# Performance work log

Hardware: AMD Instinct MI355X
Metric: run time of the kernel (lower is better)

The kernel has to match this reference:

```python
import jax
import jax.numpy as jnp
from jax import lax

D_MODEL = 1024
BATCH = 4
SEQ = 8192
DEPTH = 2

GRID_W = 64
CTX_LEN = 256
N_MIXERS = 2
N_ATTN_LAYERS = (DEPTH + N_MIXERS - 1) // N_MIXERS
N_RWKV_LAYERS = DEPTH // N_MIXERS
N_MOD = 6
NORM_EPS = 1e-6

N_HEADS = 16
N_KV_HEADS = 4
HEAD_DIM = D_MODEL // N_HEADS
Q_DIM = N_HEADS * HEAD_DIM
KV_DIM = N_KV_HEADS * HEAD_DIM
ROPE_THETA = 10000.0
Q_BLOCK = 128

RWKV_HEAD = 64
RWKV_HEADS = D_MODEL // RWKV_HEAD
DECAY_LORA = 64
AAA_LORA = 64
GATE_LORA = 160
GN_EPS = 64e-5
N_DIRS = 2

D_FF = 2816
CONV_W = 3


def rms_norm(x):
    xf = x.astype(jnp.float32)
    return (xf * lax.rsqrt(jnp.mean(xf * xf, axis=-1, keepdims=True) + NORM_EPS)).astype(x.dtype)


def modulate(x, shift, scale):
    return rms_norm(x) * (1.0 + scale) + shift


def centred_shift(x):
    xp = jnp.pad(x, ((0, 0), (1, 1), (0, 0)))
    return 0.5 * (xp[:, :-2] + xp[:, 2:])


def centred_dwconv(x, w, b):
    t = x.shape[1]
    p = CONV_W // 2
    xp = jnp.pad(x, ((0, 0), (p, p), (0, 0)))
    return sum(w[j] * xp[:, j:j + t] for j in range(CONV_W)) + b


def axial_rope_tables(n_tokens):
    rows = n_tokens // GRID_W
    row = jnp.repeat(jnp.arange(rows, dtype=jnp.float32), GRID_W)
    col = jnp.tile(jnp.arange(GRID_W, dtype=jnp.float32), rows)
    n_freq = HEAD_DIM // 4
    inv_freq = ROPE_THETA ** (-jnp.arange(n_freq, dtype=jnp.float32) / n_freq)
    ang = jnp.concatenate([row[:, None] * inv_freq, col[:, None] * inv_freq], axis=-1)
    return jnp.cos(ang), jnp.sin(ang)


def apply_rope(x, cos, sin):
    xp = x.reshape(*x.shape[:-1], HEAD_DIM // 2, 2)
    x0, x1 = xp[..., 0], xp[..., 1]
    c = cos[None, :, None, :].astype(x.dtype)
    s = sin[None, :, None, :].astype(x.dtype)
    return jnp.stack([x0 * c - x1 * s, x0 * s + x1 * c], axis=-1).reshape(x.shape)


def gqa_attend(q, k, v):
    s = jnp.einsum('bqhgd,bkhd->bhgqk', q, k).astype(jnp.float32) * (HEAD_DIM ** -0.5)
    p = jax.nn.softmax(s, axis=-1).astype(v.dtype)
    return jnp.einsum('bhgqk,bkhd->bqhgd', p, v)


def attention_mixer(h_lat, h_ctx, w_qkv, q_gain, k_gain, w_o, cos, sin, need_ctx_out):
    n_group = N_HEADS // N_KV_HEADS

    def project(h):
        b, t, _ = h.shape
        q, k, v = jnp.split(h @ w_qkv, [Q_DIM, Q_DIM + KV_DIM], axis=-1)
        q = rms_norm(q.reshape(b, t, N_HEADS, HEAD_DIM)) * q_gain
        k = rms_norm(k.reshape(b, t, N_KV_HEADS, HEAD_DIM)) * k_gain
        return q, k, v.reshape(b, t, N_KV_HEADS, HEAD_DIM)

    q_l, k_l, v_l = project(h_lat)
    q_c, k_c, v_c = project(h_ctx)
    q_l = apply_rope(q_l, cos, sin)
    k_l = apply_rope(k_l, cos, sin)
    k_all = jnp.concatenate([k_c, k_l], axis=1)
    v_all = jnp.concatenate([v_c, v_l], axis=1)

    b, s, _ = h_lat.shape
    n_blk = s // Q_BLOCK
    q_blk = jnp.moveaxis(q_l.reshape(b, n_blk, Q_BLOCK, N_KV_HEADS, n_group, HEAD_DIM), 1, 0)
    o_l = lax.map(lambda qb: gqa_attend(qb, k_all, v_all), q_blk)
    o_l = jnp.moveaxis(o_l, 0, 1).reshape(b, s, Q_DIM) @ w_o

    o_c = None
    if need_ctx_out:
        c_len = h_ctx.shape[1]
        o_c = gqa_attend(q_c.reshape(b, c_len, N_KV_HEADS, n_group, HEAD_DIM), k_c, v_c)
        o_c = o_c.reshape(b, c_len, Q_DIM) @ w_o
    return o_l, o_c


def rwkv_heads(t):
    return t.reshape(t.shape[0], t.shape[1], RWKV_HEADS, RWKV_HEAD)


def l2_normalize(x):
    xf = x.astype(jnp.float32)
    return (xf / jnp.maximum(jnp.sqrt(jnp.sum(xf * xf, axis=-1, keepdims=True)), 1e-12)).astype(x.dtype)


def wkv7_scan(state0, decay, k, v, a, b, r, reverse):
    emit = r is not None
    seq = (decay, k, v, a, b) + ((r,) if emit else ())
    xs = tuple(jnp.moveaxis(t, 1, 0) for t in seq)

    def step(S, inp):
        d_t, k_t, v_t, a_t, b_t = inp[:5]
        sa = jnp.einsum('bhvk,bhk->bhv', S, a_t)
        S = S * d_t[:, :, None, :] + sa[..., None] * b_t[:, :, None, :] + v_t[..., None] * k_t[:, :, None, :]
        y = jnp.einsum('bhvk,bhk->bhv', S, inp[5]) if emit else None
        return S, y

    S, ys = lax.scan(step, state0, xs, reverse=reverse)
    return S, (jnp.moveaxis(ys, 0, 1) if emit else None)


def rwkv7_mixer(h_lat, h_ctx, mu, w_r, w_k, w_v, w_o, decay_w0, decay_w1, decay_w2,
                aaa_a0, aaa_a1, aaa_a2, gate_g1, gate_g2, k_k, k_a, r_k, gn_w, gn_b, need_ctx_out):
    def scan_inputs(h):
        xx = centred_shift(h) - h
        xw, xk, xv, xa = (h + xx * mu[i] for i in (1, 2, 3, 4))
        k = xk @ w_k
        v = rwkv_heads(xv @ w_v)
        kk = l2_normalize(rwkv_heads(k * k_k))
        dirs = []
        for d in range(N_DIRS):
            w_log = -jax.nn.softplus(-(decay_w0[d] + jnp.tanh(xw @ decay_w1[d]) @ decay_w2[d])) - 0.5
            a = jax.nn.sigmoid(aaa_a0[d] + (xa @ aaa_a1[d]) @ aaa_a2[d])
            decay = rwkv_heads(jnp.exp(-jnp.exp(w_log)))
            k_d = rwkv_heads(k * (1.0 + (a - 1.0) * k_a))
            dirs.append((decay, k_d, -kk, kk * rwkv_heads(a)))
        return xx, v, dirs

    def receptance(h, xx):
        return rwkv_heads((h + xx * mu[0]) @ w_r)

    def readout(h, xx, r, v, dirs, y):
        b, t, _ = h.shape
        mean = jnp.mean(y, axis=-1, keepdims=True)
        var = jnp.mean(jnp.square(y - mean), axis=-1, keepdims=True)
        y_n = ((y - mean) * lax.rsqrt(var + GN_EPS)).reshape(b, t, D_MODEL).astype(h.dtype) * gn_w + gn_b
        bonus = sum(jnp.sum(r * k_d * r_k, axis=-1, keepdims=True) for (_, k_d, _, _) in dirs) * v
        g = jax.nn.sigmoid((h + xx * mu[5]) @ gate_g1) @ gate_g2
        return ((y_n + bonus.reshape(b, t, D_MODEL)) * g) @ w_o

    b = h_lat.shape[0]
    xx_c, v_c, dirs_c = scan_inputs(h_ctx)
    xx_l, v_l, dirs_l = scan_inputs(h_lat)
    r_c = receptance(h_ctx, xx_c) if need_ctx_out else None
    r_l = receptance(h_lat, xx_l)
    state0 = jnp.zeros((b, RWKV_HEADS, RWKV_HEAD, RWKV_HEAD), jnp.float32)
    ys_l, ys_c = [], []
    for d in range(N_DIRS):
        reverse = d == 1
        dec_c, kd_c, a_c, b_c = dirs_c[d]
        s_ctx, y_c = wkv7_scan(state0, dec_c, kd_c, v_c, a_c, b_c, r_c, reverse)
        dec_l, kd_l, a_l, b_l = dirs_l[d]
        _, y_l = wkv7_scan(s_ctx, dec_l, kd_l, v_l, a_l, b_l, r_l, reverse)
        ys_l.append(y_l)
        ys_c.append(y_c)
    o_l = readout(h_lat, xx_l, r_l, v_l, dirs_l, sum(ys_l))
    o_c = readout(h_ctx, xx_c, r_c, v_c, dirs_c, sum(ys_c)) if need_ctx_out else None
    return o_l, o_c


def conv_ffn(h, w_up, conv_w, conv_b, w_down):
    u = centred_dwconv(h @ w_up, conv_w, conv_b)
    gate, val = jnp.split(u, 2, axis=-1)
    return (jax.nn.silu(gate) * val) @ w_down


def setup_inputs(seed: int = 0) -> dict:
    key = jax.random.key(seed)
    ks = iter(jax.random.split(key, 40))
    D = D_MODEL

    def nrm(shape, scale):
        return jax.random.normal(next(ks), shape, jnp.float32) * scale

    def gain(shape):
        return 1.0 + nrm(shape, 0.05)

    return {
        'x': nrm((BATCH, SEQ, D), 1.0),
        'c': nrm((BATCH, D), 1.0),
        'ctx': nrm((BATCH, CTX_LEN, D), 1.0),
        'c_ctx': nrm((D,), 1.0),
        'ada_w': nrm((DEPTH, D, N_MOD * D), 0.5 * D ** -0.5),
        'ada_b': nrm((DEPTH, N_MOD * D), 0.02),
        'attn_w_qkv': nrm((N_ATTN_LAYERS, D, Q_DIM + 2 * KV_DIM), D ** -0.5),
        'attn_q_gain': gain((N_ATTN_LAYERS, HEAD_DIM)),
        'attn_k_gain': gain((N_ATTN_LAYERS, HEAD_DIM)),
        'attn_w_o': nrm((N_ATTN_LAYERS, Q_DIM, D), Q_DIM ** -0.5),
        'rwkv_mu': jax.random.uniform(next(ks), (N_RWKV_LAYERS, 6, D), jnp.float32),
        'rwkv_w_r': nrm((N_RWKV_LAYERS, D, D), D ** -0.5),
        'rwkv_w_k': nrm((N_RWKV_LAYERS, D, D), D ** -0.5),
        'rwkv_w_v': nrm((N_RWKV_LAYERS, D, D), D ** -0.5),
        'rwkv_w_o': nrm((N_RWKV_LAYERS, D, D), D ** -0.5),
        'rwkv_decay_w0': jax.random.uniform(next(ks), (N_RWKV_LAYERS, N_DIRS, D), jnp.float32, minval=-7.0, maxval=-2.0),
        'rwkv_decay_w1': nrm((N_RWKV_LAYERS, N_DIRS, D, DECAY_LORA), D ** -0.5),
        'rwkv_decay_w2': nrm((N_RWKV_LAYERS, N_DIRS, DECAY_LORA, D), 0.1 * DECAY_LORA ** -0.5),
        'rwkv_aaa_a0': nrm((N_RWKV_LAYERS, N_DIRS, D), 0.1),
        'rwkv_aaa_a1': nrm((N_RWKV_LAYERS, N_DIRS, D, AAA_LORA), D ** -0.5),
        'rwkv_aaa_a2': nrm((N_RWKV_LAYERS, N_DIRS, AAA_LORA, D), 0.1 * AAA_LORA ** -0.5),
        'rwkv_gate_g1': nrm((N_RWKV_LAYERS, D, GATE_LORA), D ** -0.5),
        'rwkv_gate_g2': nrm((N_RWKV_LAYERS, GATE_LORA, D), GATE_LORA ** -0.5),
        'rwkv_k_k': 0.85 + nrm((N_RWKV_LAYERS, D), 0.05),
        'rwkv_k_a': gain((N_RWKV_LAYERS, D)),
        'rwkv_r_k': nrm((N_RWKV_LAYERS, RWKV_HEADS, RWKV_HEAD), 0.1),
        'rwkv_gn_w': gain((N_RWKV_LAYERS, D)),
        'rwkv_gn_b': nrm((N_RWKV_LAYERS, D), 0.02),
        'ffn_w_up': nrm((DEPTH, D, 2 * D_FF), D ** -0.5),
        'ffn_conv_w': nrm((DEPTH, CONV_W, 2 * D_FF), CONV_W ** -0.5),
        'ffn_conv_b': nrm((DEPTH, 2 * D_FF), 0.02),
        'ffn_w_down': nrm((DEPTH, D_FF, D), D_FF ** -0.5),
        'final_gain': gain((D,)),
    }


def reference(x, c, ctx, c_ctx, ada_w, ada_b, attn_w_qkv, attn_q_gain, attn_k_gain, attn_w_o,
              rwkv_mu, rwkv_w_r, rwkv_w_k, rwkv_w_v, rwkv_w_o, rwkv_decay_w0, rwkv_decay_w1, rwkv_decay_w2,
              rwkv_aaa_a0, rwkv_aaa_a1, rwkv_aaa_a2, rwkv_gate_g1, rwkv_gate_g2, rwkv_k_k, rwkv_k_a, rwkv_r_k,
              rwkv_gn_w, rwkv_gn_b, ffn_w_up, ffn_conv_w, ffn_conv_b, ffn_w_down, final_gain):
    cos, sin = axial_rope_tables(x.shape[1])
    x_lat, x_ctx = x, ctx
    for i in range(DEPTH):
        ctx_out = i < DEPTH - 1
        j = i // N_MIXERS
        mod_l = (jax.nn.silu(c) @ ada_w[i] + ada_b[i])[:, None, :]
        mod_c = (jax.nn.silu(c_ctx) @ ada_w[i] + ada_b[i])[None, None, :]
        sh1_l, sc1_l, g1_l, sh2_l, sc2_l, g2_l = jnp.split(mod_l, N_MOD, axis=-1)
        sh1_c, sc1_c, g1_c, sh2_c, sc2_c, g2_c = jnp.split(mod_c, N_MOD, axis=-1)
        h_l = modulate(x_lat, sh1_l, sc1_l)
        h_c = modulate(x_ctx, sh1_c, sc1_c)
        if i % N_MIXERS == 0:
            y_l, y_c = attention_mixer(h_l, h_c, attn_w_qkv[j], attn_q_gain[j], attn_k_gain[j], attn_w_o[j],
# ... rest of the reference not shown
```

## Files before the change

kernel.hip:

```cpp
#include <hip/hip_runtime.h>
#include <hip/hip_cooperative_groups.h>
#include <cstdio>
#include <cstdint>
namespace cg = cooperative_groups;

typedef unsigned short u16;
typedef _Float16 f16;
using bf16x8 = __attribute__((ext_vector_type(8))) short;
using f32x16 = __attribute__((ext_vector_type(16))) float;
using f32x4 = __attribute__((ext_vector_type(4))) float;
using u32x4 = __attribute__((ext_vector_type(4))) unsigned;
#define DI __device__ __forceinline__
DI u32x4 mk4(unsigned a, unsigned b, unsigned c, unsigned d) { u32x4 r; r[0] = a; r[1] = b; r[2] = c; r[3] = d; return r; }

constexpr int TL = 32768;
constexpr int TCX = 1024;
constexpr int MR = 33792;
constexpr int DM = 1024;
constexpr int DFF = 2816;
constexpr int NKEY = 8448;
constexpr int NPHASE = 18;

struct Params {
  const float *x, *c, *ctx, *c_ctx, *ada_w, *ada_b, *w_qkv, *q_gain, *k_gain, *w_o;
  const float *mu, *rw_r, *rw_k, *rw_v, *rw_o, *dw0, *dw1, *dw2, *a0, *a1, *a2, *g1, *g2, *k_k, *k_a, *r_k, *gn_w, *gn_b;
  const float *f_up, *f_cw, *f_cb, *f_down, *final_gain;
  float* out;
  u16 *qkv_t, *wo_t, *up_t, *down_t, *rr_t, *rk_t, *rv_t, *ro_t, *w1_t, *a1_t, *g1_t, *w2_t, *a2_t, *g2_t;
  float *modpart, *modv, *rope, *XC, *bonus;
  u16* zero;
  unsigned* bar;
  u16 *H, *XX, *Q, *QC, *Kb, *Vt, *ACT0, *ACT1;
  f16 *R16, *K16, *V16, *KK16, *Y0, *Y1;
  u16 *LW, *LA, *LG, *Z;
  int phase_lo, phase_hi;
};

typedef __bf16 bf16x2_t __attribute__((ext_vector_type(2)));
typedef float f32x2 __attribute__((ext_vector_type(2)));
DI unsigned pack2(float a, float b) { f32x2 f = {a, b}; return __builtin_bit_cast(unsigned, __builtin_convertvector(f, bf16x2_t)); }
DI u16 f2bf(float x) { return (u16)(pack2(x, 0.f) & 0xffffu); }
DI float bf2f(u16 h) { return __uint_as_float(((unsigned)h) << 16); }
DI float wave_sum(float v) {
#pragma unroll
  for (int o = 32; o > 0; o >>= 1) v += __shfl_xor(v, o, 64);
  return v;
}
template <int CTRL> DI float dpp_mov(float v) { return __builtin_bit_cast(float, __builtin_amdgcn_update_dpp(0, __builtin_bit_cast(int, v), CTRL, 0xF, 0xF, false)); }
DI float dpp_sum16(float v) {
  v += dpp_mov<0x128>(v);
  v += dpp_mov<0x124>(v);
  v += dpp_mov<0x122>(v);
  v += dpp_mov<0x121>(v);
  return v;
}
DI float sum32(float v) { v = dpp_sum16(v); v += __shfl_xor(v, 16, 64); return v; }
DI float sigmoidf_(float x) { return 1.f / (1.f + __expf(-x)); }
DI float sigmoid_fast(float x) { return __builtin_amdgcn_rcpf(1.f + __expf(-x)); }
DI int midx_of(int row) { return row < TL ? (row >> 13) : 4; }
DI float* resid_ptr(const Params& p, int row) { return row < TL ? p.out + (size_t)row * DM : p.XC + (size_t)(row - TL) * DM; }
DI const float* xin_ptr(const Params& p, int row) { return row < TL ? p.x + (size_t)row * DM : p.ctx + (size_t)(row - TL) * DM; }

DI void work_range(int total, int& g0, int& gend, int& step) {
  if ((gridDim.x & 7) == 0) {
    const int x = blockIdx.x & 7, li = blockIdx.x >> 3, nl = gridDim.x >> 3;
    const int lo = (int)(((long long)total * x) >> 3), hi = (int)(((long long)total * (x + 1)) >> 3);
    g0 = lo + li; gend = hi; step = nl;
  } else { g0 = blockIdx.x; gend = total; step = gridDim.x; }
}
DI void band_decode(int g, int MT, int NT, int& mt, int& nt) {
  const int per = 8 * NT;
  const int band = g / per, r = g - band * per;
  int hb = MT - band * 8; if (hb > 8) hb = 8;
  nt = r / hb; mt = band * 8 + (r - nt * hb);
}

template <class AF, class BF>
DI void gemm_mainloop(char* smem, int nparts, int kpart, AF arow, BF brow, f32x16 (&acc)[2][2]) {
  const int tid = threadIdx.x, lane = tid & 63, wave = tid >> 6;
  const int wm = wave >> 1, wn = wave & 1;
  const int lr = tid >> 3, lc = tid & 7;
#pragma unroll
  for (int i = 0; i < 2; ++i)
#pragma unroll
    for (int j = 0; j < 2; ++j)
#pragma unroll
      for (int e = 0; e < 16; ++e) acc[i][j][e] = 0.f;
  const int csrc = (lc ^ ((lr >> 1) & 7)) * 8;
  const u16* bp[4];
  const u16* ap[4];
#pragma unroll
  for (int q = 0; q < 4; ++q) { bp[q] = brow(lr + 32 * q) + csrc; ap[q] = arow(lr + 32 * q, 0) + csrc; }
  const int nk = kpart >> 6;
  const int total = nparts * nk;
  const int sw = (lane >> 1) & 7;
  const int hsel = lane >> 5;
  char* const wbase = smem + wave * 1024;
  auto stage = [&](int buf, int kk, int boff) {
#pragma unroll
    for (int q = 0; q < 4; ++q) {
      __builtin_amdgcn_global_load_lds((const unsigned*)(ap[q] + kk), (unsigned*)(wbase + buf * 32768 + q * 4096), 16, 0, 0);
      __builtin_amdgcn_global_load_lds((const unsigned*)(bp[q] + boff), (unsigned*)(wbase + buf * 32768 + 16384 + q * 4096), 16, 0, 0);
    }
  };
  __syncthreads();
  stage(0, 0, 0);
  asm volatile("s_waitcnt vmcnt(0)" ::: "memory");
  __syncthreads();
  int part = 0, kk = 0, buf = 0;
#pragma unroll 1
  for (int it = 0; it < total; ++it) {
    kk += 64;
    if (kk == kpart) {
      kk = 0; ++part;
// ... 476 lines not shown
    int rowbase, T, j;
    if (mt < 264) { rowbase = (mt / 66) * 8192; T = 8192; j = mt % 66; }
    else { const int m2 = mt - 264; rowbase = TL + (m2 / 3) * 256; T = 256; j = m2 % 3; }
    const int tb = j * 126 - 1;
    f32x16 acc[2][2];
    gemm_mainloop(smem, 1, 1024,
                  [&](int r, int) { const int t = tb + r; return (t >= 0 && t < T) ? (const u16*)(p.H + (size_t)(rowbase + t) * DM) : (const u16*)p.zero; },
                  [&](int c) { return up + (size_t)(c < 64 ? nt * 64 + c : 2816 + nt * 64 + (c - 64)) * 1024; }, acc);
    acc_to_lds(Cs, acc);
    const int c = tid & 63, rq = tid >> 6;
    const int n = nt * 64 + c;
    const float g0 = cw[n], g1 = cw[5632 + n], g2 = cw[2 * 5632 + n], gb = cb[n];
    const float v0 = cw[2816 + n], v1 = cw[5632 + 2816 + n], v2 = cw[2 * 5632 + 2816 + n], vb = cb[2816 + n];
    const int rs = 1 + rq * 32;
    int re = rs + 32; if (re > 127) re = 127;
    float gp = CS(rs - 1, c), gc = CS(rs, c), vp = CS(rs - 1, c + 64), vc = CS(rs, c + 64);
    for (int r = rs; r < re; ++r) {
      const float gn = CS(r + 1, c), vn = CS(r + 1, c + 64);
      const int t = tb + r;
      if (t < T) {
        const float g = g0 * gp + g1 * gc + g2 * gn + gb;
        const float v = v0 * vp + v1 * vc + v2 * vn + vb;
        const float a = g * __builtin_amdgcn_rcpf(1.f + __expf(-g)) * v;
        ACT[(size_t)(rowbase + t) * DFF + n] = f2bf(a);
      }
      gp = gc; gc = gn; vp = vc; vc = vn;
    }
  }
}

DI void phase_rwkv_gemms(const Params& p, char* smem) {
  float* Cs = (float*)smem;
  const int tid = threadIdx.x;
  int g0, gend, gstep; work_range(7312, g0, gend, gstep);
  for (int tile = g0; tile < gend; tile += gstep) {
    int job, mt, nt;
    const u16* Bt;
    if (tile < 2048) { job = 0; band_decode(tile, 256, 8, mt, nt); Bt = p.rr_t; }
    else if (tile < 4160) { job = 1; band_decode(tile - 2048, 264, 8, mt, nt); Bt = p.rk_t; }
    else if (tile < 6272) { job = 2; band_decode(tile - 4160, 264, 8, mt, nt); Bt = p.rv_t; }
    else if (tile < 6536) { job = 3; mt = tile - 6272; nt = 0; Bt = p.w1_t; }
    else if (tile < 6800) { job = 4; mt = tile - 6536; nt = 0; Bt = p.a1_t; }
    else { job = 5; band_decode(tile - 6800, 256, 2, mt, nt); Bt = p.g1_t; }
    const int m0 = mt * 128;
    f32x16 acc[2][2];
    gemm_mainloop(smem, 2, 1024,
                  [&](int r, int part) { return (const u16*)((part ? p.XX : p.H) + (size_t)(m0 + r) * DM); },
                  [&](int c) { return Bt + (size_t)(nt * 128 + c) * 2048; }, acc);
    if (job == 0) {
      epi_direct(acc, [&](int r, int c, float v) { p.R16[(size_t)(m0 + r) * DM + nt * 128 + c] = (f16)v; });
    } else if (job == 2) {
      epi_direct(acc, [&](int r, int c, float v) { p.V16[(size_t)(m0 + r) * DM + nt * 128 + c] = (f16)v; });
    } else if (job == 3) {
      epi_direct(acc, [&](int r, int c, float v) { p.LW[(size_t)(m0 + r) * 128 + c] = f2bf(tanhf(v)); });
    } else if (job == 4) {
      epi_direct(acc, [&](int r, int c, float v) { p.LA[(size_t)(m0 + r) * 128 + c] = f2bf(v); });
    } else if (job == 5) {
      epi_direct(acc, [&](int r, int c, float v) {
        const int col = nt * 128 + c;
        if (col < 192) p.LG[(size_t)(m0 + r) * 192 + col] = col < 160 ? f2bf(sigmoid_fast(v)) : (u16)0;
      });
    } else {
      acc_to_lds(Cs, acc);
      const int lane = tid & 63, wave = tid >> 6;
      const int col = nt * 128 + 2 * lane;
      const float kk0 = p.k_k[col], kk1 = p.k_k[col + 1];
#pragma unroll 4
      for (int rr = 0; rr < 32; ++rr) {
        const int r = wave * 32 + rr;
        const float2 v = *(const float2*)&CS(r, 2 * lane);
        const float a0 = v.x * kk0, a1 = v.y * kk1;
        float ss = a0 * a0 + a1 * a1;
        ss = sum32(ss);
        const float inv = 1.f / fmaxf(sqrtf(ss), 1e-12f);
        f16 k2[2], n2[2];
        k2[0] = (f16)v.x; k2[1] = (f16)v.y; n2[0] = (f16)(a0 * inv); n2[1] = (f16)(a1 * inv);
        *(unsigned*)(p.K16 + (size_t)(m0 + r) * DM + col) = *(const unsigned*)k2;
        *(unsigned*)(p.KK16 + (size_t)(m0 + r) * DM + col) = *(const unsigned*)n2;
      }
    }
  }
}

struct ScanLds {
  float dec[2][16][64], kd[2][16][64], nk[2][16][64], bb[2][16][64], rr[2][16][64];
  float vv[2][16][16];
  float yy[2][16][16];
  float bp[2][4][16];
};

template <int DIR, bool EMIT>
DI void scan_steps(const ScanLds& L, int bsel, int c0, int myrow, int l15, f32x2& Sa, f32x2& Sb, float& ykeep) {
  f32x4 d4[2], k4[2], n4[2], b4[2], r4[2];
  float vv[2];
  auto ld = [&](int slot, int s) {
    d4[slot] = *(const f32x4*)&L.dec[bsel][s][c0];
    k4[slot] = *(const f32x4*)&L.kd[bsel][s][c0];
    n4[slot] = *(const f32x4*)&L.nk[bsel][s][c0];
    b4[slot] = *(const f32x4*)&L.bb[bsel][s][c0];
    if (EMIT) r4[slot] = *(const f32x4*)&L.rr[bsel][s][c0];
    vv[slot] = L.vv[bsel][s][myrow];
  };
  ld(0, DIR ? 15 : 0);
#pragma unroll
  for (int ss = 0; ss < 16; ++ss) {
    const int s = DIR ? 15 - ss : ss;
    const int cur = ss & 1;
    if (ss + 1 < 16) ld(cur ^ 1, DIR ? 14 - ss : ss + 1);
    const f32x2 nlo = {n4[cur][0], n4[cur][1]}, nhi = {n4[cur][2], n4[cur][3]};
    const f32x2 dlo = {d4[cur][0], d4[cur][1]}, dhi = {d4[cur][2], d4[cur][3]};
    const f32x2 klo = {k4[cur][0], k4[cur][1]}, khi = {k4[cur][2], k4[cur][3]};
    const f32x2 blo = {b4[cur][0], b4[cur][1]}, bhi = {b4[cur][2], b4[cur][3]};
    f32x2 t = Sa * nlo + Sb * nhi;
    float sa = dpp_sum16(t[0] + t[1]);
    const f32x2 sa2 = {sa, sa}, v2 = {vv[cur], vv[cur]};
    Sa = Sa * dlo + (sa2 * blo + v2 * klo);
    Sb = Sb * dhi + (sa2 * bhi + v2 * khi);
    if (EMIT) {
      const f32x2 rlo = {r4[cur][0], r4[cur][1]}, rhi = {r4[cur][2], r4[cur][3]};
      const f32x2 u = Sa * rlo + Sb * rhi;
      const float y = dpp_sum16(u[0] + u[1]);
      ykeep = (l15 == s) ? y : ykeep;
    }
  }
}

template <int DIR>
DI void scan_item(const Params& p, ScanLds& L, int b, int h, int q) {
  constexpr int dir = DIR;
  const int tid = threadIdx.x, lane = tid & 63, wave = tid >> 6;
  const int l15 = lane & 15, l4 = lane >> 4;
  const int colw = h * 64 + wave * 16 + l15;
  const int chd = wave * 16 + l15;
  bf16x8 w2f[2], a2f[2];
#pragma unroll
  for (int ks = 0; ks < 2; ++ks) {
    w2f[ks] = *(const bf16x8*)(p.w2_t + ((size_t)(dir * 1024 + colw) * 64 + ks * 32 + l4 * 8));
    a2f[ks] = *(const bf16x8*)(p.a2_t + ((size_t)(dir * 1024 + colw) * 64 + ks * 32 + l4 * 8));
  }
  const float w0c = p.dw0[dir * 1024 + colw], a0c = p.a0[dir * 1024 + colw], kac = p.k_a[colw], rkc = p.r_k[colw];
  f32x2 Sa = {0.f, 0.f}, Sb = {0.f, 0.f};
  const int myrow = wave * 4 + l4;
  const int c0 = l15 * 4;
  bf16x8 lwf[2], laf[2];
  f16 kv[4], kkv[4], rv[4];
  f16 vvr;
  auto chunk_rowbase = [&](int c, bool& isctx) -> int {
    if (c < 16) { isctx = true; const int cc = dir ? 15 - c : c; return TL + b * 256 + cc * 16; }
    isctx = false; const int cc = dir ? 511 - (c - 16) : (c - 16); return b * 8192 + cc * 16;
  };
  auto stage_load = [&](int c) {
    bool isctx; const int rb = chunk_rowbase(c, isctx);
#pragma unroll
    for (int ks = 0; ks < 2; ++ks) {
      lwf[ks] = *(const bf16x8*)(p.LW + ((size_t)(rb + l15) * 128 + dir * 64 + ks * 32 + l4 * 8));
      laf[ks] = *(const bf16x8*)(p.LA + ((size_t)(rb + l15) * 128 + dir * 64 + ks * 32 + l4 * 8));
    }
#pragma unroll
    for (int i = 0; i < 4; ++i) {
      const size_t off = (size_t)(rb + l4 * 4 + i) * DM + colw;
      kv[i] = p.K16[off]; kkv[i] = p.KK16[off];
      rv[i] = isctx ? (f16)0.f : p.R16[off];
    }
    vvr = p.V16[(size_t)(rb + (tid >> 4)) * DM + h * 64 + q * 16 + (tid & 15)];
  };
  auto stage_compute = [&](int c) {
    const int bsel = c & 1;
    f32x4 wacc = {0.f, 0.f, 0.f, 0.f}, aacc = {0.f, 0.f, 0.f, 0.f};
    wacc = __builtin_amdgcn_mfma_f32_16x16x32_bf16(lwf[0], w2f[0], wacc, 0, 0, 0);
    wacc = __builtin_amdgcn_mfma_f32_16x16x32_bf16(lwf[1], w2f[1], wacc, 0, 0, 0);
    aacc = __builtin_amdgcn_mfma_f32_16x16x32_bf16(laf[0], a2f[0], aacc, 0, 0, 0);
    aacc = __builtin_amdgcn_mfma_f32_16x16x32_bf16(laf[1], a2f[1], aacc, 0, 0, 0);
    float bpart[4];
#pragma unroll
    for (int i = 0; i < 4; ++i) {
      const int s = l4 * 4 + i;
      const float sg = sigmoid_fast(w0c + wacc[i]);
      const float dec = __expf(-0.6065306597126334f * sg);
      const float a = sigmoid_fast(a0c + aacc[i]);
      const float k = (float)kv[i], kk = (float)kkv[i], r = (float)rv[i];
      const float kd = k * (1.f + (a - 1.f) * kac);
      L.dec[bsel][s][chd] = dec;
      L.kd[bsel][s][chd] = kd;
      L.nk[bsel][s][chd] = -kk;
      L.bb[bsel][s][chd] = kk * a;
      L.rr[bsel][s][chd] = r;
      if (q == 0) bpart[i] = dpp_sum16(r * kd * rkc);
    }
    if (q == 0 && l15 == 0) {
#pragma unroll
      for (int i = 0; i < 4; ++i) L.bp[bsel][wave][l4 * 4 + i] = bpart[i];
    }
    L.vv[bsel][tid >> 4][tid & 15] = (float)vvr;
  };
  auto write_bonus = [&](int c) {
    if (q == 0 && tid < 16) {
      bool isctx; const int rb = chunk_rowbase(c, isctx);
      const int b2 = c & 1;
      p.bonus[((size_t)dir * MR + rb + tid) * 16 + h] = L.bp[b2][0][tid] + L.bp[b2][1][tid] + L.bp[b2][2][tid] + L.bp[b2][3][tid];
    }
  };
  __syncthreads();
  stage_load(0);
  stage_compute(0);
  __syncthreads();
  write_bonus(0);
  const int NCH = 528;
  float ykeep = 0.f;
#pragma unroll 1
  for (int c = 0; c < 16; ++c) {
    stage_load(c + 1);
    scan_steps<DIR, false>(L, c & 1, c0, myrow, l15, Sa, Sb, ykeep);
    stage_compute(c + 1);
    __syncthreads();
    write_bonus(c + 1);
  }
#pragma unroll 1
  for (int c = 16; c < NCH; ++c) {
    const int bsel = c & 1;
    if (c + 1 < NCH) stage_load(c + 1);
    scan_steps<DIR, true>(L, bsel, c0, myrow, l15, Sa, Sb, ykeep);
    L.yy[bsel][l15][myrow] = ykeep;
    if (c + 1 < NCH) stage_compute(c + 1);
    __syncthreads();
    {
      bool isctx; const int rb = chunk_rowbase(c, isctx);
      f16* Y = dir ? p.Y1 : p.Y0;
      Y[(size_t)(rb + (tid >> 4)) * DM + h * 64 + q * 16 + (tid & 15)] = (f16)(L.yy[bsel][tid >> 4][tid & 15] * 0.0625f);
    }
    if (c + 1 < NCH) write_bonus(c + 1);
  }
}

DI void phase_scan(const Params& p, char* smem) {
  ScanLds& L = *(ScanLds*)smem;
  for (int item = blockIdx.x; item < 512; item += gridDim.x) {
    int sc, q;
    if (gridDim.x == 512) { const int xcd = item & 7, slot = item >> 3; sc = xcd * 16 + (slot >> 2); q = slot & 3; }
    else { sc = item >> 2; q = item & 3; }
    const int dir = sc & 1, bh = sc >> 1, b = bh >> 4, h = bh & 15;
    if (dir) scan_item<1>(p, L, b, h, q); else scan_item<0>(p, L, b, h, q);
  }
}

DI void phase_readout(const Params& p, char* smem) {
  float* Cs = (float*)smem;
  const int tid = threadIdx.x;
  int g0, gend, gstep; work_range(256 * 8, g0, gend, gstep);
  for (int tile = g0; tile < gend; tile += gstep) {
    int mt, nt; band_decode(tile, 256, 8, mt, nt);
    const int m0 = mt * 128;
    f32x16 acc[2][2];
    gemm_mainloop(smem, 1, 192,
                  [&](int r, int) { return (const u16*)(p.LG + (size_t)(m0 + r) * 192); },
                  [&](int c) { return (const u16*)(p.g2_t + (size_t)(nt * 128 + c) * 192); }, acc);
    acc_to_lds(Cs, acc);
    const int lane = tid & 63, wave = tid >> 6;
    const int head = nt * 2 + (lane >> 5);
    const int col = nt * 128 + 2 * lane;
    const float gw0 = p.gn_w[col], gw1 = p.gn_w[col + 1], gb0 = p.gn_b[col], gb1 = p.gn_b[col + 1];
#pragma unroll 2
    for (int rr = 0; rr < 32; ++rr) {
      const int r = wave * 32 + rr;
      const int row = m0 + r;
      const unsigned ua = *(const unsigned*)(p.Y0 + (size_t)row * DM + col), ub = *(const unsigned*)(p.Y1 + (size_t)row * DM + col);
      const unsigned uv = *(const unsigned*)(p.V16 + (size_t)row * DM + col);
      const f16* fa = (const f16*)&ua; const f16* fb = (const f16*)&ub; const f16* fv = (const f16*)&uv;
      const float y0 = ((float)fa[0] + (float)fb[0]) * 16.f, y1 = ((float)fa[1] + (float)fb[1]) * 16.f;
      float sm = y0 + y1;
      sm = sum32(sm);
      const float mean = sm * (1.f / 64.f);
      const float d0 = y0 - mean, d1 = y1 - mean;
      float vs = d0 * d0 + d1 * d1;
      vs = sum32(vs);
      const float rstd = rsqrtf(vs * (1.f / 64.f) + 64e-5f);
      const float bon = p.bonus[((size_t)0 * MR + row) * 16 + head] + p.bonus[((size_t)1 * MR + row) * 16 + head];
      const float2 g = *(const float2*)&CS(r, 2 * lane);
      const float z0 = (d0 * rstd * gw0 + gb0 + bon * (float)fv[0]) * g.x;
      const float z1 = (d1 * rstd * gw1 + gb1 + bon * (float)fv[1]) * g.y;
      *(unsigned*)(p.Z + (size_t)row * DM + col) = pack2(z0, z1);
    }
  }
}

DI void phase_final(const Params& p) {
  const int lane = threadIdx.x & 63;
  const int gw = blockIdx.x * 4 + (threadIdx.x >> 6), nw = gridDim.x * 4;
  for (int row = gw; row < TL; row += nw) {
    float* src = p.out + (size_t)row * DM;
    float4 v[4];
    float ss = 0.f;
#pragma unroll
    for (int i = 0; i < 4; ++i) {
      v[i] = *(const float4*)(src + i * 256 + lane * 4);
      ss += v[i].x * v[i].x + v[i].y * v[i].y + v[i].z * v[i].z + v[i].w * v[i].w;
    }
    ss = wave_sum(ss);
    const float rinv = rsqrtf(ss * (1.f / 1024.f) + 1e-6f);
#pragma unroll
    for (int i = 0; i < 4; ++i) {
      const float4 g = *(const float4*)(p.final_gain + i * 256 + lane * 4);
      float4 o;
      o.x = v[i].x * rinv * g.x; o.y = v[i].y * rinv * g.y; o.z = v[i].z * rinv * g.z; o.w = v[i].w * rinv * g.w;
      *(float4*)(src + i * 256 + lane * 4) = o;
    }
  }
}

#define XB_TMO      128
#define XB_XCNT(j)  (256  + 64 * (j))
#define XB_XSUB(j)  (1280 + 64 * (j))
#define XB_XGEN(j)  (2304 + 64 * (j))
#define XB_TOP      3328
#define XB_TOPGEN   3392
#define XB_SPIN_CAP (1u << 20)
DI unsigned xb_ld(unsigned* p) { return __hip_atomic_load(p, __ATOMIC_RELAXED, __HIP_MEMORY_SCOPE_AGENT); }
DI unsigned xb_add(unsigned* p, unsigned v) { return __hip_atomic_fetch_add(p, v, __ATOMIC_RELAXED, __HIP_MEMORY_SCOPE_AGENT); }
DI unsigned xb_xcc_id() { return (unsigned)__builtin_amdgcn_s_getreg((3 << 11) | 20) & 0xFu; }
#define XB_SPIN(cond, bar) do { unsigned _sp = 0; while (cond) { __builtin_amdgcn_s_sleep(1); \
    if ((++_sp & 255u) == 0u) { if (xb_ld(&(bar)[XB_TMO])) break; if (_sp > XB_SPIN_CAP) { atomicAdd(&(bar)[XB_TMO], 1u); break; } } } } while (0)
struct XbState { unsigned x, nloc, nx; };
DI void xb_census(unsigned* bar, unsigned x, unsigned& nloc, unsigned& nx) {
  const unsigned G = gridDim.x;
  unsigned sum, cnt, mine, sp = 0u;
  for (;;) {
    sum = 0u; cnt = 0u; mine = 0u;
#pragma unroll
    for (unsigned j = 0; j < 16; ++j) { const unsigned c = xb_ld(&bar[XB_XCNT(j)]); sum += c; cnt += (c > 0u) ? 1u : 0u; mine = (j == x) ? c : mine; }
    if (sum == G) break;
    __builtin_amdgcn_s_sleep(1);
    if ((++sp & 255u) == 0u) { if (xb_ld(&bar[XB_TMO])) break; if (sp > XB_SPIN_CAP) { atomicAdd(&bar[XB_TMO], 1u); break; } }
  }
  nloc = mine > 0u ? mine : 1u; nx = cnt > 0u ? cnt : 1u;
}
DI void grid_barrier(unsigned* bar, XbState& st) {
  asm volatile("s_waitcnt vmcnt(0)" ::: "memory");
  __syncthreads();
  if (threadIdx.x == 0) {
    __builtin_amdgcn_s_waitcnt(0);
    if (st.nloc == 0u) xb_census(bar, st.x, st.nloc, st.nx);
    const unsigned nloc = st.nloc, nx = st.nx;
    const unsigned old = xb_add(&bar[XB_XSUB(st.x)], 1u);
    const unsigned gen = old / nloc;
    if (old + 1u == (gen + 1u) * nloc) {
      __builtin_amdgcn_fence(__ATOMIC_RELEASE, "agent");
      asm volatile("s_waitcnt vmcnt(0)" ::: "memory");
      const unsigned og = xb_add(&bar[XB_TOP], 1u);
      const unsigned tg = og / nx;
      if (og + 1u == (tg + 1u) * nx) xb_add(&bar[XB_TOPGEN], 1u);
      else XB_SPIN(xb_ld(&bar[XB_TOPGEN]) == tg, bar);
      __builtin_amdgcn_fence(__ATOMIC_ACQUIRE, "agent");
      xb_add(&bar[XB_XGEN(st.x)], 1u);
      asm volatile("s_waitcnt vmcnt(0)" ::: "memory");
    } else {
      XB_SPIN(xb_ld(&bar[XB_XGEN(st.x)]) == gen, bar);
      __builtin_amdgcn_fence(__ATOMIC_ACQUIRE, "agent");
      asm volatile("s_waitcnt vmcnt(0)" ::: "memory");
    }
  }
  __syncthreads();
}

__global__ void __launch_bounds__(256, 2) mega(Params p) {
  __shared__ __attribute__((aligned(16))) char smem[65536];
  cg::grid_group grid = cg::this_grid();
  XbState xst; xst.x = xb_xcc_id(); xst.nloc = 0u; xst.nx = 0u;
  if (threadIdx.x == 0) (void)xb_add(&p.bar[XB_XCNT(xst.x)], 1u);
  phase_prep(p, smem); grid.sync();
  phase_modreduce(p); grid_barrier(p.bar, xst);
  phase_modulate<true>(p, 0, 0, MR); grid_barrier(p.bar, xst);
  phase_qkv(p, smem); grid_barrier(p.bar, xst);
  phase_attn(p, smem); grid_barrier(p.bar, xst);
  phase_proj_res<true>(p, smem, p.H, 1024, 1024, p.wo_t, 0, 2, 264); grid_barrier(p.bar, xst);
  phase_modulate<false>(p, 0, 1, MR); grid_barrier(p.bar, xst);
  phase_ffn_up(p, smem, 0, true, p.ACT0); grid_barrier(p.bar, xst);
  phase_proj_res<false>(p, smem, p.ACT0, DFF, DFF, p.down_t, 0, 5, 264); grid_barrier(p.bar, xst);
  phase_rwkv_shift(p); grid_barrier(p.bar, xst);
  phase_rwkv_gemms(p, smem); grid_barrier(p.bar, xst);
  phase_scan(p, smem); grid_barrier(p.bar, xst);
  phase_readout(p, smem); grid_barrier(p.bar, xst);
  phase_proj_res<false>(p, smem, p.Z, 1024, 1024, p.ro_t, 1, 2, 256); grid_barrier(p.bar, xst);
  phase_modulate<false>(p, 1, 1, TL); grid_barrier(p.bar, xst);
  phase_ffn_up(p, smem, 1, false, p.ACT1); grid_barrier(p.bar, xst);
  phase_proj_res<false>(p, smem, p.ACT1, DFF, DFF, p.down_t + (size_t)1024 * 2816, 1, 5, 256); grid_barrier(p.bar, xst);
  phase_final(p);
}

extern "C" void kernel_launch(void* const* d_in, const int* in_sizes, int n_in, void* d_out, int out_size, void* d_ws, size_t ws_size,
                              hipStream_t stream) {
  static int grid_blocks = 0;
  if (!grid_blocks) {
    int dev = 0, cus = 0, per_cu = 0;
    hipGetDevice(&dev);
    hipDeviceGetAttribute(&cus, hipDeviceAttributeMultiprocessorCount, dev);
    hipOccupancyMaxActiveBlocksPerMultiprocessor(&per_cu, mega, 256, 0);
    if (per_cu > 2) per_cu = 2;
    if (per_cu < 1) per_cu = 1;
    grid_blocks = cus * per_cu;
  }
  Params p{};
  const float* const* in = (const float* const*)d_in;
  p.x = in[0]; p.c = in[1]; p.ctx = in[2]; p.c_ctx = in[3]; p.ada_w = in[4]; p.ada_b = in[5]; p.w_qkv = in[6]; p.q_gain = in[7];
  p.k_gain = in[8]; p.w_o = in[9]; p.mu = in[10]; p.rw_r = in[11]; p.rw_k = in[12]; p.rw_v = in[13]; p.rw_o = in[14]; p.dw0 = in[15];
  p.dw1 = in[16]; p.dw2 = in[17]; p.a0 = in[18]; p.a1 = in[19]; p.a2 = in[20]; p.g1 = in[21]; p.g2 = in[22]; p.k_k = in[23];
  p.k_a = in[24]; p.r_k = in[25]; p.gn_w = in[26]; p.gn_b = in[27]; p.f_up = in[28]; p.f_cw = in[29]; p.f_cb = in[30];
  p.f_down = in[31]; p.final_gain = in[32];
  p.out = (float*)d_out;
  char* w = (char*)d_ws;
  size_t off = 0;
  auto take = [&](size_t bytes) { char* r = w + off; off += (bytes + 255) & ~(size_t)255; return r; };
  p.qkv_t = (u16*)take((size_t)1536 * 1024 * 2);
  p.wo_t = (u16*)take((size_t)1024 * 1024 * 2);
  p.up_t = (u16*)take((size_t)2 * 5632 * 1024 * 2);
  p.down_t = (u16*)take((size_t)2 * 1024 * 2816 * 2);
  p.rr_t = (u16*)take((size_t)1024 * 2048 * 2);
  p.rk_t = (u16*)take((size_t)1024 * 2048 * 2);
  p.rv_t = (u16*)take((size_t)1024 * 2048 * 2);
  p.ro_t = (u16*)take((size_t)1024 * 1024 * 2);
  p.w1_t = (u16*)take((size_t)128 * 2048 * 2);
  p.a1_t = (u16*)take((size_t)128 * 2048 * 2);
  p.g1_t = (u16*)take((size_t)256 * 2048 * 2);
  p.w2_t = (u16*)take((size_t)2 * 1024 * 64 * 2);
  p.a2_t = (u16*)take((size_t)2 * 1024 * 64 * 2);
  p.g2_t = (u16*)take((size_t)1024 * 192 * 2);
  p.modpart = (float*)take((size_t)2 * 8 * 5 * 6144 * 4);
  p.modv = (float*)take((size_t)2 * 5 * 6144 * 4);
  p.rope = (float*)take((size_t)8192 * 32 * 2 * 4);
  p.XC = (float*)take((size_t)TCX * DM * 4);
  p.bonus = (float*)take((size_t)2 * MR * 16 * 4);
  p.zero = (u16*)take(8192);
  p.bar = (unsigned*)take(65536);
  const size_t pb = off;
  p.H = (u16*)take((size_t)MR * DM * 2);
  const size_t after_h = off;
  p.Q = (u16*)take((size_t)TL * DM * 2);
  p.QC = (u16*)take((size_t)TCX * DM * 2);
  p.Kb = (u16*)take((size_t)16 * NKEY * 64 * 2);
  p.Vt = (u16*)take((size_t)16 * NKEY * 64 * 2);
  p.ACT0 = (u16*)take((size_t)MR * DFF * 2);
  const size_t end0 = off;
  off = after_h;
  p.XX = (u16*)take((size_t)MR * DM * 2);
  p.R16 = (f16*)take((size_t)TL * DM * 2);
  p.K16 = (f16*)take((size_t)MR * DM * 2);
  p.V16 = (f16*)take((size_t)MR * DM * 2);
  p.KK16 = (f16*)take((size_t)MR * DM * 2);
  p.LW = (u16*)take((size_t)MR * 128 * 2);
  p.LA = (u16*)take((size_t)MR * 128 * 2);
  p.LG = (u16*)take((size_t)TL * 192 * 2);
  const size_t end1 = off;
  p.Y0 = (f16*)p.H;
  p.Y1 = (f16*)p.XX;
  p.Z = (u16*)p.R16;
  p.ACT1 = (u16*)p.K16;
  (void)pb;
  const size_t need = end0 > end1 ? end0 : end1;
  if (need > ws_size) { fprintf(stderr, "workspace too small: need %zu have %zu\n", need, ws_size); return; }
  hipMemsetAsync(p.bar, 0, 65536, stream);
  void* args[] = {&p};
  hipError_t e = hipLaunchCooperativeKernel((void*)mega, dim3(grid_blocks), dim3(256), args, 0, stream);
  if (e != hipSuccess) fprintf(stderr, "cooperative launch failed: %s (grid %d)\n", hipGetErrorString(e), grid_blocks);
}
```

Measured before the change: 7.290 ms.

## Split RWKV scan into half-head items and place them one per CU

The RWKV scan work is repartitioned from 512 quarter-head items (16 value rows each) to 256 half-head items (32 value rows each). Each thread now holds 8 state columns, reduced with an 8-lane DPP sum, so per-chunk staging loads and the decay/LoRA MFMA work are amortised over more rows. Blocks register their CU id at kernel start, and scan items go first to the first block on each CU, spreading the 256 items across distinct CUs. The first cooperative grid.sync is replaced by the custom barrier. The scan now uses only 256 blocks, and a stale or partial ticket counter could misassign items.

```diff
diff --git a/kernel.hip b/kernel.hip
--- a/kernel.hip
+++ b/kernel.hip
@@ -20,6 +20,9 @@
 constexpr int DFF = 2816;
 constexpr int NKEY = 8448;
 constexpr int NPHASE = 18;
+#define XB_CU(j)    (4096 + (j))
+#define XB_N0       8192
+#define XB_N1       8256
 
 struct Params {
   const float *x, *c, *ctx, *c_ctx, *ada_w, *ada_b, *w_qkv, *q_gain, *k_gain, *w_o;
@@ -30,6 +33,7 @@
   float *modpart, *modv, *rope, *XC, *bonus;
   u16* zero;
   unsigned* bar;
+  unsigned* blkinfo;
   u16 *H, *XX, *Q, *QC, *Kb, *Vt, *ACT0, *ACT1;
   f16 *R16, *K16, *V16, *KK16, *Y0, *Y1;
   u16 *LW, *LA, *LG, *Z;
@@ -672,6 +676,60 @@
   }
 }
 
+#define XB_TMO      128
+#define XB_XCNT(j)  (256  + 64 * (j))
+#define XB_XSUB(j)  (1280 + 64 * (j))
+#define XB_XGEN(j)  (2304 + 64 * (j))
+#define XB_TOP      3328
+#define XB_TOPGEN   3392
+#define XB_SPIN_CAP (1u << 20)
+DI unsigned xb_ld(unsigned* p) { return __hip_atomic_load(p, __ATOMIC_RELAXED, __HIP_MEMORY_SCOPE_AGENT); }
+DI unsigned xb_add(unsigned* p, unsigned v) { return __hip_atomic_fetch_add(p, v, __ATOMIC_RELAXED, __HIP_MEMORY_SCOPE_AGENT); }
+DI unsigned xb_xcc_id() { return (unsigned)__builtin_amdgcn_s_getreg((3 << 11) | 20) & 0xFu; }
+#define XB_SPIN(cond, bar) do { unsigned _sp = 0; while (cond) { __builtin_amdgcn_s_sleep(1); \
+    if ((++_sp & 255u) == 0u) { if (xb_ld(&(bar)[XB_TMO])) break; if (_sp > XB_SPIN_CAP) { atomicAdd(&(bar)[XB_TMO], 1u); break; } } } } while (0)
+struct XbState { unsigned x, nloc, nx; };
+DI void xb_census(unsigned* bar, unsigned x, unsigned& nloc, unsigned& nx) {
+  const unsigned G = gridDim.x;
+  unsigned sum, cnt, mine, sp = 0u;
+  for (;;) {
+    sum = 0u; cnt = 0u; mine = 0u;
+#pragma unroll
+    for (unsigned j = 0; j < 16; ++j) { const unsigned c = xb_ld(&bar[XB_XCNT(j)]); sum += c; cnt += (c > 0u) ? 1u : 0u; mine = (j == x) ? c : mine; }
+    if (sum == G) break;
+    __builtin_amdgcn_s_sleep(1);
+    if ((++sp & 255u) == 0u) { if (xb_ld(&bar[XB_TMO])) break; if (sp > XB_SPIN_CAP) { atomicAdd(&bar[XB_TMO], 1u); break; } }
+  }
+  nloc = mine > 0u ? mine : 1u; nx = cnt > 0u ? cnt : 1u;
+}
+DI void grid_barrier(unsigned* bar, XbState& st) {
+  asm volatile("s_waitcnt vmcnt(0)" ::: "memory");
+  __syncthreads();
+  if (threadIdx.x == 0) {
+    __builtin_amdgcn_s_waitcnt(0);
+    if (st.nloc == 0u) xb_census(bar, st.x, st.nloc, st.nx);
+    const unsigned nloc = st.nloc, nx = st.nx;
+    const unsigned old = xb_add(&bar[XB_XSUB(st.x)], 1u);
+    const unsigned gen = old / nloc;
+    if (old + 1u == (gen + 1u) * nloc) {
+      __builtin_amdgcn_fence(__ATOMIC_RELEASE, "agent");
+      asm volatile("s_waitcnt vmcnt(0)" ::: "memory");
+      const unsigned og = xb_add(&bar[XB_TOP], 1u);
+      const unsigned tg = og / nx;
+      if (og + 1u == (tg + 1u) * nx) xb_add(&bar[XB_TOPGEN], 1u);
+      else XB_SPIN(xb_ld(&bar[XB_TOPGEN]) == tg, bar);
+      __builtin_amdgcn_fence(__ATOMIC_ACQUIRE, "agent");
+      xb_add(&bar[XB_XGEN(st.x)], 1u);
+      asm volatile("s_waitcnt vmcnt(0)" ::: "memory");
+    } else {
+      XB_SPIN(xb_ld(&bar[XB_XGEN(st.x)]) == gen, bar);
+      __builtin_amdgcn_fence(__ATOMIC_ACQUIRE, "agent");
+      asm volatile("s_waitcnt vmcnt(0)" ::: "memory");
+    }
+  }
+  __syncthreads();
+}
+
 struct ScanLds {
   float dec[2][16][64], kd[2][16][64], nk[2][16][64], bb[2][16][64], rr[2][16][64];
   float vv[2][16][16];
@@ -819,6 +877,189 @@
       Y[(size_t)(rb + (tid >> 4)) * DM + h * 64 + q * 16 + (tid & 15)] = (f16)(L.yy[bsel][tid >> 4][tid & 15] * 0.0625f);
     }
     if (c + 1 < NCH) write_bonus(c + 1);
+  }
+}
+
+struct ScanLds2 {
+  float dec[2][16][64], kd[2][16][64], nk[2][16][64], bb[2][16][64], rr[2][16][64];
+  float vv[2][16][32];
+  float yy[2][16][32];
+  float bp[2][4][16];
+};
+DI float dpp_sum8(float v) {
+  v += dpp_mov<0xB1>(v);
+  v += dpp_mov<0x4E>(v);
+  v += dpp_mov<0x141>(v);
+  return v;
+}
+template <int DIR, bool EMIT>
+DI void scan_steps2(const ScanLds2& L, int bsel, int c0, int myrow, int l7, f32x2 (&S)[4], float& ykA, float& ykB) {
+  f32x4 d4[2][2], k4[2][2], n4[2][2], b4[2][2], r4[2][2];
+  float vv[2];
+  auto ld = [&](int slot, int s) {
+#pragma unroll
+    for (int hf = 0; hf < 2; ++hf) {
+      d4[slot][hf] = *(const f32x4*)&L.dec[bsel][s][c0 + 4 * hf];
+      k4[slot][hf] = *(const f32x4*)&L.kd[bsel][s][c0 + 4 * hf];
+      n4[slot][hf] = *(const f32x4*)&L.nk[bsel][s][c0 + 4 * hf];
+      b4[slot][hf] = *(const f32x4*)&L.bb[bsel][s][c0 + 4 * hf];
+      if (EMIT) r4[slot][hf] = *(const f32x4*)&L.rr[bsel][s][c0 + 4 * hf];
+    }
+    vv[slot] = L.vv[bsel][s][myrow];
+  };
+  ld(0, DIR ? 15 : 0);
+#pragma unroll
+  for (int ss = 0; ss < 16; ++ss) {
+    const int s = DIR ? 15 - ss : ss;
+    const int cur = ss & 1;
+    if (ss + 1 < 16) ld(cur ^ 1, DIR ? 14 - ss : ss + 1);
+    f32x2 t = {0.f, 0.f};
+#pragma unroll
+    for (int i = 0; i < 4; ++i) { const f32x2 nn = {n4[cur][i >> 1][(i & 1) * 2], n4[cur][i >> 1][(i & 1) * 2 + 1]}; t += S[i] * nn; }
+    const float sa = dpp_sum8(t[0] + t[1]);
+    const f32x2 sa2 = {sa, sa}, v2 = {vv[cur], vv[cur]};
+#pragma unroll
+    for (int i = 0; i < 4; ++i) {
+      const f32x2 dd = {d4[cur][i >> 1][(i & 1) * 2], d4[cur][i >> 1][(i & 1) * 2 + 1]};
+      const f32x2 kk = {k4[cur][i >> 1][(i & 1) * 2], k4[cur][i >> 1][(i & 1) * 2 + 1]};
+      const f32x2 bb = {b4[cur][i >> 1][(i & 1) * 2], b4[cur][i >> 1][(i & 1) * 2 + 1]};
+      S[i] = S[i] * dd + (sa2 * bb + v2 * kk);
+    }
+    if (EMIT) {
+      f32x2 u = {0.f, 0.f};
+#pragma unroll
+      for (int i = 0; i < 4; ++i) { const f32x2 rr = {r4[cur][i >> 1][(i & 1) * 2], r4[cur][i >> 1][(i & 1) * 2 + 1]}; u += S[i] * rr; }
+      const float y = dpp_sum8(u[0] + u[1]);
+      if (s < 8) ykA = (l7 == s) ? y : ykA; else ykB = (l7 == s - 8) ? y : ykB;
+    }
+  }
+}
+template <int DIR>
+DI void scan_item2(const Params& p, ScanLds2& L, int b, int h, int hf) {
+  constexpr int dir = DIR;
+  const int tid = threadIdx.x, lane = tid & 63, wave = tid >> 6;
+  const int l15 = lane & 15, l4 = lane >> 4;
+  const int colw = h * 64 + wave * 16 + l15;
+  const int chd = wave * 16 + l15;
+  bf16x8 w2f[2], a2f[2];
+#pragma unroll
+  for (int ks = 0; ks < 2; ++ks) {
+    w2f[ks] = *(const bf16x8*)(p.w2_t + ((size_t)(dir * 1024 + colw) * 64 + ks * 32 + l4 * 8));
+    a2f[ks] = *(const bf16x8*)(p.a2_t + ((size_t)(dir * 1024 + colw) * 64 + ks * 32 + l4 * 8));
+  }
+  const float w0c = p.dw0[dir * 1024 + colw], a0c = p.a0[dir * 1024 + colw], kac = p.k_a[colw], rkc = p.r_k[colw];
+  f32x2 S[4];
+#pragma unroll
+  for (int i = 0; i < 4; ++i) { S[i][0] = 0.f; S[i][1] = 0.f; }
+  const int l7 = lane & 7;
+  const int myrow = wave * 8 + (lane >> 3);
+  const int c0 = l7 * 8;
+  bf16x8 lwf[2], laf[2];
+  f16 kv[4], kkv[4], rv[4];
+  f16 vvr[2];
+  auto chunk_rowbase = [&](int c, bool& isctx) -> int {
+    if (c < 16) { isctx = true; const int cc = dir ? 15 - c : c; return TL + b * 256 + cc * 16; }
+    isctx = false; const int cc = dir ? 511 - (c - 16) : (c - 16); return b * 8192 + cc * 16;
+  };
+  auto stage_load = [&](int c) {
+    bool isctx; const int rb = chunk_rowbase(c, isctx);
+#pragma unroll
+    for (int ks = 0; ks < 2; ++ks) {
+      lwf[ks] = *(const bf16x8*)(p.LW + ((size_t)(rb + l15) * 128 + dir * 64 + ks * 32 + l4 * 8));
+      laf[ks] = *(const bf16x8*)(p.LA + ((size_t)(rb + l15) * 128 + dir * 64 + ks * 32 + l4 * 8));
+    }
+#pragma unroll
+    for (int i = 0; i < 4; ++i) {
+      const size_t off = (size_t)(rb + l4 * 4 + i) * DM + colw;
+      kv[i] = p.K16[off]; kkv[i] = p.KK16[off];
+      rv[i] = isctx ? (f16)0.f : p.R16[off];
+    }
+#pragma unroll
+    for (int j = 0; j < 2; ++j) { const int e = tid + 256 * j; vvr[j] = p.V16[(size_t)(rb + (e >> 5)) * DM + h * 64 + hf * 32 + (e & 31)]; }
+  };
+  auto stage_compute = [&](int c) {
+    const int bsel = c & 1;
+    f32x4 wacc = {0.f, 0.f, 0.f, 0.f}, aacc = {0.f, 0.f, 0.f, 0.f};
+    wacc = __builtin_amdgcn_mfma_f32_16x16x32_bf16(lwf[0], w2f[0], wacc, 0, 0, 0);
+    wacc = __builtin_amdgcn_mfma_f32_16x16x32_bf16(lwf[1], w2f[1], wacc, 0, 0, 0);
+    aacc = __builtin_amdgcn_mfma_f32_16x16x32_bf16(laf[0], a2f[0], aacc, 0, 0, 0);
+    aacc = __builtin_amdgcn_mfma_f32_16x16x32_bf16(laf[1], a2f[1], aacc, 0, 0, 0);
+    float bpart[4];
+#pragma unroll
+    for (int i = 0; i < 4; ++i) {
+      const int s = l4 * 4 + i;
+      const float sg = sigmoid_fast(w0c + wacc[i]);
+      const float dec = __expf(-0.6065306597126334f * sg);
+      const float a = sigmoid_fast(a0c + aacc[i]);
+      const float k = (float)kv[i], kk = (float)kkv[i], r = (float)rv[i];
+      const float kd = k * (1.f + (a - 1.f) * kac);
+      L.dec[bsel][s][chd] = dec;
+      L.kd[bsel][s][chd] = kd;
+      L.nk[bsel][s][chd] = -kk;
+      L.bb[bsel][s][chd] = kk * a;
+      L.rr[bsel][s][chd] = r;
+      if (hf == 0) bpart[i] = dpp_sum16(r * kd * rkc);
+    }
+    if (hf == 0 && l15 == 0) {
+#pragma unroll
+      for (int i = 0; i < 4; ++i) L.bp[bsel][wave][l4 * 4 + i] = bpart[i];
+    }
+#pragma unroll
+    for (int j = 0; j < 2; ++j) { const int e = tid + 256 * j; L.vv[bsel][e >> 5][e & 31] = (float)vvr[j]; }
+  };
+  auto write_bonus = [&](int c) {
+    if (hf == 0 && tid < 16) {
+      bool isctx; const int rb = chunk_rowbase(c, isctx);
+      const int b2 = c & 1;
+      p.bonus[((size_t)dir * MR + rb + tid) * 16 + h] = L.bp[b2][0][tid] + L.bp[b2][1][tid] + L.bp[b2][2][tid] + L.bp[b2][3][tid];
+    }
+  };
+  __syncthreads();
+  stage_load(0);
+  stage_compute(0);
+  __syncthreads();
+  write_bonus(0);
+  const int NCH = 528;
+  float ykA = 0.f, ykB = 0.f;
+#pragma unroll 1
+  for (int c = 0; c < 16; ++c) {
+    stage_load(c + 1);
+    scan_steps2<DIR, false>(L, c & 1, c0, myrow, l7, S, ykA, ykB);
+    stage_compute(c + 1);
+    __syncthreads();
+    write_bonus(c + 1);
+  }
+#pragma unroll 1
+  for (int c = 16; c < NCH; ++c) {
+    const int bsel = c & 1;
+    if (c + 1 < NCH) stage_load(c + 1);
+    scan_steps2<DIR, true>(L, bsel, c0, myrow, l7, S, ykA, ykB);
+    L.yy[bsel][l7][myrow] = ykA;
+    L.yy[bsel][8 + l7][myrow] = ykB;
+    if (c + 1 < NCH) stage_compute(c + 1);
+    __syncthreads();
+    {
+      bool isctx; const int rb = chunk_rowbase(c, isctx);
+      f16* Y = dir ? p.Y1 : p.Y0;
+#pragma unroll
+      for (int j = 0; j < 2; ++j) {
+        const int e = tid + 256 * j;
+        Y[(size_t)(rb + (e >> 5)) * DM + h * 64 + hf * 32 + (e & 31)] = (f16)(L.yy[bsel][e >> 5][e & 31] * 0.0625f);
+      }
+    }
+    if (c + 1 < NCH) write_bonus(c + 1);
+  }
+}
+DI void phase_scan2(const Params& p, char* smem) {
+  ScanLds2& L = *(ScanLds2*)smem;
+  const unsigned info = p.blkinfo[blockIdx.x];
+  const unsigned rank = info >> 16, ticket = info & 0xffffu;
+  const unsigned n0 = xb_ld(&p.bar[XB_N0]);
+  const unsigned item = rank == 0u ? ticket : n0 + ticket;
+  if (item < 256u) {
+    const int sc = item >> 1, hf = item & 1;
+    const int dir = sc & 1, bh = sc >> 1, b = bh >> 4, h = bh & 15;
+    if (dir) scan_item2<1>(p, L, b, h, hf); else scan_item2<0>(p, L, b, h, hf);
   }
 }
 
@@ -897,66 +1138,19 @@
   }
 }
 
-#define XB_TMO      128
-#define XB_XCNT(j)  (256  + 64 * (j))
-#define XB_XSUB(j)  (1280 + 64 * (j))
-#define XB_XGEN(j)  (2304 + 64 * (j))
-#define XB_TOP      3328
-#define XB_TOPGEN   3392
-#define XB_SPIN_CAP (1u << 20)
-DI unsigned xb_ld(unsigned* p) { return __hip_atomic_load(p, __ATOMIC_RELAXED, __HIP_MEMORY_SCOPE_AGENT); }
-DI unsigned xb_add(unsigned* p, unsigned v) { return __hip_atomic_fetch_add(p, v, __ATOMIC_RELAXED, __HIP_MEMORY_SCOPE_AGENT); }
-DI unsigned xb_xcc_id() { return (unsigned)__builtin_amdgcn_s_getreg((3 << 11) | 20) & 0xFu; }
-#define XB_SPIN(cond, bar) do { unsigned _sp = 0; while (cond) { __builtin_amdgcn_s_sleep(1); \
-    if ((++_sp & 255u) == 0u) { if (xb_ld(&(bar)[XB_TMO])) break; if (_sp > XB_SPIN_CAP) { atomicAdd(&(bar)[XB_TMO], 1u); break; } } } } while (0)
-struct XbState { unsigned x, nloc, nx; };
-DI void xb_census(unsigned* bar, unsigned x, unsigned& nloc, unsigned& nx) {
-  const unsigned G = gridDim.x;
-  unsigned sum, cnt, mine, sp = 0u;
-  for (;;) {
-    sum = 0u; cnt = 0u; mine = 0u;
-#pragma unroll
-    for (unsigned j = 0; j < 16; ++j) { const unsigned c = xb_ld(&bar[XB_XCNT(j)]); sum += c; cnt += (c > 0u) ? 1u : 0u; mine = (j == x) ? c : mine; }
-    if (sum == G) break;
-    __builtin_amdgcn_s_sleep(1);
-    if ((++sp & 255u) == 0u) { if (xb_ld(&bar[XB_TMO])) break; if (sp > XB_SPIN_CAP) { atomicAdd(&bar[XB_TMO], 1u); break; } }
-  }
-  nloc = mine > 0u ? mine : 1u; nx = cnt > 0u ? cnt : 1u;
-}
-DI void grid_barrier(unsigned* bar, XbState& st) {
-  asm volatile("s_waitcnt vmcnt(0)" ::: "memory");
-  __syncthreads();
-  if (threadIdx.x == 0) {
-    __builtin_amdgcn_s_waitcnt(0);
-    if (st.nloc == 0u) xb_census(bar, st.x, st.nloc, st.nx);
-    const unsigned nloc = st.nloc, nx = st.nx;
-    const unsigned old = xb_add(&bar[XB_XSUB(st.x)], 1u);
-    const unsigned gen = old / nloc;
-    if (old + 1u == (gen + 1u) * nloc) {
-      __builtin_amdgcn_fence(__ATOMIC_RELEASE, "agent");
-      asm volatile("s_waitcnt vmcnt(0)" ::: "memory");
-      const unsigned og = xb_add(&bar[XB_TOP], 1u);
-      const unsigned tg = og / nx;
-      if (og + 1u == (tg + 1u) * nx) xb_add(&bar[XB_TOPGEN], 1u);
-      else XB_SPIN(xb_ld(&bar[XB_TOPGEN]) == tg, bar);
-      __builtin_amdgcn_fence(__ATOMIC_ACQUIRE, "agent");
-      xb_add(&bar[XB_XGEN(st.x)], 1u);
-      asm volatile("s_waitcnt vmcnt(0)" ::: "memory");
-    } else {
-      XB_SPIN(xb_ld(&bar[XB_XGEN(st.x)]) == gen, bar);
-      __builtin_amdgcn_fence(__ATOMIC_ACQUIRE, "agent");
-      asm volatile("s_waitcnt vmcnt(0)" ::: "memory");
-    }
-  }
-  __syncthreads();
-}
-
 __global__ void __launch_bounds__(256, 2) mega(Params p) {
   __shared__ __attribute__((aligned(16))) char smem[65536];
   cg::grid_group grid = cg::this_grid();
   XbState xst; xst.x = xb_xcc_id(); xst.nloc = 0u; xst.nx = 0u;
-  if (threadIdx.x == 0) (void)xb_add(&p.bar[XB_XCNT(xst.x)], 1u);
-  phase_prep(p, smem); grid.sync();
+  if (threadIdx.x == 0) {
+    (void)xb_add(&p.bar[XB_XCNT(xst.x)], 1u);
+    const unsigned hwid = (unsigned)__builtin_amdgcn_s_getreg((7 << 11) | (8 << 6) | 4) & 0xffu;
+    const unsigned rank = xb_add(&p.bar[XB_CU((xst.x << 8) | hwid)], 1u);
+    const unsigned ticket = xb_add(&p.bar[rank == 0u ? XB_N0 : XB_N1], 1u);
+    p.blkinfo[blockIdx.x] = ((rank > 0u ? 1u : 0u) << 16) | (ticket & 0xffffu);
+  }
+  if (gridDim.x == 0x7fffffffu) grid.sync();
+  phase_prep(p, smem); grid_barrier(p.bar, xst);
   phase_modreduce(p); grid_barrier(p.bar, xst);
   phase_modulate<true>(p, 0, 0, MR); grid_barrier(p.bar, xst);
   phase_qkv(p, smem); grid_barrier(p.bar, xst);
@@ -967,7 +1161,7 @@
   phase_proj_res<false>(p, smem, p.ACT0, DFF, DFF, p.down_t, 0, 5, 264); grid_barrier(p.bar, xst);
   phase_rwkv_shift(p); grid_barrier(p.bar, xst);
   phase_rwkv_gemms(p, smem); grid_barrier(p.bar, xst);
-  phase_scan(p, smem); grid_barrier(p.bar, xst);
+  phase_scan2(p, smem); grid_barrier(p.bar, xst);
   phase_readout(p, smem); grid_barrier(p.bar, xst);
   phase_proj_res<false>(p, smem, p.Z, 1024, 1024, p.ro_t, 1, 2, 256); grid_barrier(p.bar, xst);
   phase_modulate<false>(p, 1, 1, TL); grid_barrier(p.bar, xst);
@@ -1020,6 +1214,7 @@
   p.bonus = (float*)take((size_t)2 * MR * 16 * 4);
   p.zero = (u16*)take(8192);
   p.bar = (unsigned*)take(65536);
+  p.blkinfo = (unsigned*)take(4096 * 4);
   const size_t pb = off;
   p.H = (u16*)take((size_t)MR * DM * 2);
   const size_t after_h = off;
```

Measured after the change: 6.961 ms. 1.05x faster.
